# Kernel tuning notes

Measured on AMD Instinct MI355X. Metric: run time of the kernel, lower is better.

The kernel has to match this reference:

```python
"""Two layers of a chunk-causal hybrid streaming-encoder trunk (Hymba-style parallel head groups).

Per layer:
  x += W_o [ Retention_group(h) || StickBreaking_group(h) ],  h = RMSNorm(x), one combined input projection
  x += CrossAttn(RMSNorm(x), RMSNorm(mem))   (4 heads, QK-norm, 256 memory tokens)
  x += W_down relu(W_up RMSNorm(x))^2
Inputs: x (BATCH, SEQ, D_MODEL) f32, mem (BATCH, 256, D_MODEL) f32, per-layer weights stacked on a leading DEPTH axis.
Output: (BATCH, SEQ, D_MODEL).
"""
import jax, jax.numpy as jnp
from jax import lax

D_MODEL = 1024
BATCH = 8
SEQ = 2048
DEPTH = 2

CHUNK = 64
N_MEM = 256
D_MIX = D_MODEL
RET_HEADS = 4
RET_HD = 128
RET_WIDTH = RET_HEADS * RET_HD
SB_HEADS = 8
SB_HD = 64
SB_WIDTH = SB_HEADS * SB_HD
IN_COLS = 4 * RET_WIDTH + 3 * SB_WIDTH
X_HEADS = 4
X_HD = D_MODEL // X_HEADS
D_FF = 4 * D_MODEL
SB_BLOCK = 128
EPS = 1e-6
ROPE_BASE = 10000.0


def _rmsnorm(x, g):
    xf = x.astype(jnp.float32)
    y = xf * lax.rsqrt(jnp.mean(xf * xf, axis=-1, keepdims=True) + EPS)
    return (y * g.astype(jnp.float32)).astype(x.dtype)


def _rotary(x):
    s, hd = x.shape[1], x.shape[-1]
    half = hd // 2
    inv = 1.0 / (ROPE_BASE ** jnp.linspace(0.0, 1.0, half, dtype=jnp.float32))
    ang = jnp.arange(s, dtype=jnp.float32)[:, None] * inv[None, :]
    cos = jnp.cos(ang)[None, :, None, :]
    sin = jnp.sin(ang)[None, :, None, :]
    xf = x.astype(jnp.float32)
    x1, x2 = xf[..., :half], xf[..., half:]
    return jnp.concatenate([x1 * cos - x2 * sin, x1 * sin + x2 * cos], axis=-1).astype(x.dtype)


def _retention(q, k, v):
    """Chunkwise-recurrent multi-scale retention, chunk-causal.
    q, k, v: (B, S, H, d). Decay gamma_h = 1 - 2^(-5-h).
    Within a chunk: weight gamma^|i-j| (whole chunk visible); across chunks: gamma^(t-s) via recurrent state.
    Returns (B, S, H, d) float32."""
    b, s, h, d = q.shape
    nc = s // CHUNK
    f32 = jnp.float32
    log_gamma = jnp.log1p(-jnp.exp2(-5.0 - jnp.arange(h, dtype=f32)))
    qf = q.astype(f32).reshape(b, nc, CHUNK, h, d)
    kf = k.astype(f32).reshape(b, nc, CHUNK, h, d) * (d ** -0.5)
    vf = v.astype(f32).reshape(b, nc, CHUNK, h, d)
    idx = jnp.arange(CHUNK, dtype=f32)
    dist = jnp.abs(idx[:, None] - idx[None, :])
    dmask = jnp.exp(log_gamma[:, None, None] * dist)
    scores = jnp.einsum('bnihd,bnjhd->bnhij', qf, kf) * dmask
    o_intra = jnp.einsum('bnhij,bnjhe->bnihe', scores, vf)
    k_dec = jnp.exp(log_gamma[None, :] * (CHUNK - 1.0 - idx)[:, None])
    u = jnp.einsum('bnjhd,bnjhe->nbhde', kf * k_dec[:, :, None], vf)
    chunk_decay = jnp.exp(log_gamma * CHUNK)[None, :, None, None]

    def step(state, u_c):
        return state * chunk_decay + u_c, state

    _, s_before = lax.scan(step, jnp.zeros_like(u[0]), u)
    q_dec = jnp.exp(log_gamma[None, :] * (idx + 1.0)[:, None])
    o_inter = jnp.einsum('bnihd,nbhde->bnihe', qf * q_dec[:, :, None], s_before)
    return (o_intra + o_inter).reshape(b, s, h, d)


def _stick_breaking(q, k, v):
    """Stick-breaking attention, strictly causal per frame, no positional encoding.
    beta[t,s] = sigmoid(q_t.k_s/sqrt(d)); A[t,s] = beta[t,s] * prod_{s<j<t}(1-beta[t,j]) in log space.
    q, k, v: (B, S, H, d); swept in SB_BLOCK query blocks over keys [0, block end). Returns float32."""
    b, s, h, d = q.shape
    scale = d ** -0.5
    outs = []
    for blk in range(s // SB_BLOCK):
        q0 = blk * SB_BLOCK
        end = q0 + SB_BLOCK
        qb = q[:, q0:end].astype(jnp.float32)
        kb = k[:, :end].astype(jnp.float32)
        vb = v[:, :end].astype(jnp.float32)
        z = jnp.einsum('bthd,bshd->bhts', qb, kb) * scale
        t_idx = q0 + jnp.arange(SB_BLOCK)[:, None]
        s_idx = jnp.arange(end)[None, :]
        strict = s_idx < t_idx
        log_beta = jax.nn.log_sigmoid(z)
        log_1m = jnp.where(strict, jax.nn.log_sigmoid(-z), 0.0)
        after = lax.cumsum(log_1m, axis=3, reverse=True) - log_1m
        a = jnp.where(strict, jnp.exp(log_beta + after), 0.0)
        outs.append(jnp.einsum('bhts,bshd->bthd', a, vb))
    return jnp.concatenate(outs, axis=1)


def setup_inputs(seed: int = 0) -> dict:
    key = jax.random.key(seed)
    ks = jax.random.split(key, 20)
    f32 = jnp.float32

    def w(k, shape, fan_in, gain=1.0):
        return jax.random.normal(k, shape, f32) * (gain * fan_in ** -0.5)

    def g(k, shape):
        return 1.0 + 0.02 * jax.random.normal(k, shape, f32)

    return {
        "x": jax.random.normal(ks[0], (BATCH, SEQ, D_MODEL), f32),
        "mem": jax.random.normal(ks[1], (BATCH, N_MEM, D_MODEL), f32),
        "g_mix": g(ks[2], (DEPTH, D_MODEL)),
        "w_in": w(ks[3], (DEPTH, D_MODEL, IN_COLS), D_MODEL),
        "g_ret_out": g(ks[4], (DEPTH, RET_HEADS, RET_HD)),
        "g_sb_out": g(ks[5], (DEPTH, SB_WIDTH)),
        "w_mix_out": w(ks[6], (DEPTH, D_MIX, D_MODEL), D_MIX, 0.5),
        "g_cross": g(ks[7], (DEPTH, D_MODEL)),
        "g_mem": g(ks[8], (DEPTH, D_MODEL)),
        "w_xq": w(ks[9], (DEPTH, D_MODEL, D_MODEL), D_MODEL),
        "w_xkv": w(ks[10], (DEPTH, D_MODEL, 2 * D_MODEL), D_MODEL),
        "g_qn": g(ks[11], (DEPTH, X_HD)),
        "g_kn": g(ks[12], (DEPTH, X_HD)),
        "w_xo": w(ks[13], (DEPTH, D_MODEL, D_MODEL), D_MODEL, 0.5),
        "g_mlp": g(ks[14], (DEPTH, D_MODEL)),
        "w_up": w(ks[15], (DEPTH, D_MODEL, D_FF), D_MODEL),
        "w_down": w(ks[16], (DEPTH, D_FF, D_MODEL), D_FF, 0.5),
    }


def reference(x, mem, g_mix, w_in, g_ret_out, g_sb_out, w_mix_out, g_cross, g_mem,
              w_xq, w_xkv, g_qn, g_kn, w_xo, g_mlp, w_up, w_down):
    b, s, _ = x.shape
    m = mem.shape[1]
    splits = [RET_WIDTH, 2 * RET_WIDTH, 3 * RET_WIDTH, 4 * RET_WIDTH,
              4 * RET_WIDTH + SB_WIDTH, 4 * RET_WIDTH + 2 * SB_WIDTH]
    for l in range(DEPTH):
        h = _rmsnorm(x, g_mix[l])
        proj = h @ w_in[l]
        rq, rk, rv, rg, sq, sk, sv = jnp.split(proj, splits, axis=-1)
        rq = _rotary(rq.reshape(b, s, RET_HEADS, RET_HD))
        rk = _rotary(rk.reshape(b, s, RET_HEADS, RET_HD))
        rv = rv.reshape(b, s, RET_HEADS, RET_HD)
        o_ret = _rmsnorm(_retention(rq, rk, rv), g_ret_out[l])
        o_ret = o_ret.reshape(b, s, RET_WIDTH).astype(x.dtype) * jax.nn.silu(rg)
        o_sb = _stick_breaking(sq.reshape(b, s, SB_HEADS, SB_HD),
                               sk.reshape(b, s, SB_HEADS, SB_HD),
                               sv.reshape(b, s, SB_HEADS, SB_HD))
        o_sb = _rmsnorm(o_sb.reshape(b, s, SB_WIDTH), g_sb_out[l]).astype(x.dtype)
        x = x + jnp.concatenate([o_ret, o_sb], axis=-1) @ w_mix_out[l]

        hq = _rmsnorm(x, g_cross[l])
        mn = _rmsnorm(mem, g_mem[l])
        q = _rmsnorm((hq @ w_xq[l]).reshape(b, s, X_HEADS, X_HD), g_qn[l])
        kv = mn @ w_xkv[l]
        k, v = jnp.split(kv, 2, axis=-1)
        k = _rmsnorm(k.reshape(b, m, X_HEADS, X_HD), g_kn[l])
        v = v.reshape(b, m, X_HEADS, X_HD)
        sc = jnp.einsum('bthd,bmhd->bhtm', q, k).astype(jnp.float32) * (X_HD ** -0.5)
        p = jax.nn.softmax(sc, axis=-1).astype(v.dtype)
        o = jnp.einsum('bhtm,bmhd->bthd', p, v).reshape(b, s, D_MODEL)
        x = x + o @ w_xo[l]

        hm = _rmsnorm(x, g_mlp[l])
        x = x + jnp.square(jax.nn.relu(hm @ w_up[l])) @ w_down[l]
    return x
```

## Files before the change

kernel.hip:

```cpp
#include <hip/hip_runtime.h>
#include <hip/hip_cooperative_groups.h>
#include <cstdio>
#include <cstdint>
namespace cg = cooperative_groups;

#define LAS __attribute__((address_space(3)))
typedef unsigned short bf16;
typedef short bf16x8 __attribute__((ext_vector_type(8)));
typedef short s16x4 __attribute__((ext_vector_type(4)));
typedef float f32x2 __attribute__((ext_vector_type(2)));
typedef float f32x4 __attribute__((ext_vector_type(4)));
typedef float f32x16 __attribute__((ext_vector_type(16)));
typedef unsigned u32x2 __attribute__((ext_vector_type(2)));
typedef unsigned u32x4 __attribute__((ext_vector_type(4)));
typedef __bf16 bf16x2_t __attribute__((ext_vector_type(2)));

constexpr int T_TOK = 16384, DM = 1024, SEQ = 2048, NB = 8, NMEM = 256, MROWS = NB * NMEM, INC = 3584, FF = 4096;
constexpr float EPS = 1e-6f;
constexpr size_t MiB = 1u << 20;
constexpr size_t WS_W = 0, W_LAYER = 33 * MiB;
constexpr size_t WO_IN = 0, WO_MIX = 3584ull * 2048, WO_XQ = 4608ull * 2048, WO_XKV = 5632ull * 2048, WO_XO = 7680ull * 2048, WO_UP = 8704ull * 2048, WO_DOWN = 12800ull * 2048;
constexpr size_t WS_XB = 66 * MiB;
constexpr size_t WS_R1 = 98 * MiB;
constexpr size_t WS_O = WS_R1 + 32 * MiB;
// ... 184 lines not shown
    const char* cA = (const char*)g.A + (size_t)cur.pm * tstepA; const char* cB = (const char*)g.Bt + (size_t)cur.pn * tstepB;
    PG8_STAGE(PG8_SB(0, 0), cB, voffB); PG8_STAGE(PG8_SB(0, 1), cB + hstepB, voffB); PG8_STAGE(PG8_SA(0, 0), cA, voffA); PG8_STAGE(PG8_SA(0, 1), cA + hstepA, voffA);
    if (wr == 1) PG8_BAR;
    PG8_WAIT_V(2); PG8_BAR;
    PG8_STAGE(PG8_SB(1, 0), cB + kstep, voffB); PG8_STAGE(PG8_SA(1, 0), cA + kstep, voffA); PG8_STAGE(PG8_SB(1, 1), cB + hstepB + kstep, voffB);
    PG8_WAIT_V(6); PG8_BAR;
    for (;;) {
        const bool has_next = S.next(ui + 1, nxt);
        const char* nA = has_next ? (const char*)g.A + (size_t)nxt.pm * tstepA : cA; const char* nB = has_next ? (const char*)g.Bt + (size_t)nxt.pn * tstepB : cB;
        for (int t = 0; t < nt; t += 2) {
            const bool last = (t == nt - 2);
            const char* a1 = cA + PG8_AO(t + 1);
            const char* a2 = last ? nA : cA + PG8_AO(t + 2); const char* b2 = last ? nB : cB + (size_t)(t + 2) * kstep;
            const char* a3 = last ? nA + kstep : cA + PG8_AO(t + 3); const char* b3 = b2 + kstep;
            if constexpr (HOOK != 0) {
                if (t == tj) {
                    int fro = fr; asm volatile("" : "+v"(fro));
#pragma unroll
                    for (int ai = 0; ai < 2; ++ai)
#pragma unroll
                        for (int m = 0; m < 4; ++m) {
                            float rs;
                            if constexpr (HOOK == 2) rs = ((const LAS float*)(lds + MISC_OFF + 1024))[ai * HALF + wr * 64 + m * 16 + fro];
                            else { const int row = cur.pm * BM + ai * HALF + wr * 64 + m * 16 + fro;
                                const f32x4 s0 = *(const f32x4*)(g.hpart + (size_t)row * 8), s1 = *(const f32x4*)(g.hpart + (size_t)row * 8 + 4);
                                rs = rsqrtf((((s0[0] + s0[1]) + (s0[2] + s0[3])) + ((s1[0] + s1[1]) + (s1[2] + s1[3]))) * (1.0f / 512.0f) + EPS); }
#pragma unroll
                            for (int bj = 0; bj < 2; ++bj)
#pragma unroll
                                for (int n = 0; n < 2; ++n) acc[ai][bj][m][n] = acc[ai][bj][m][n] * rs;
                        }
                }
            }
            PG8_LDB(B0, 0, 0); PG8_LDB(B1, 0, 1); PG8_SCHED; PG8_LDA(At, 0, 0); PG8_STAGE(PG8_SA(1, 1), a1 + hstepA, voffA);
            PG8_WAIT_V(8); PG8_WAIT_L(0); PG8_BAR; PG8_MMA(0, 0, At, B0); PG8_MMA(0, 1, At, B1); PG8_BAR; PG8_SCHED;
            PG8_LDA(At, 0, 1); PG8_STAGE(PG8_SB(0, 0), b2, voffB); PG8_STAGE(PG8_SB(0, 1), b2 + hstepB, voffB); PG8_STAGE(PG8_SA(0, 0), a2, voffA);
            PG8_WAIT_V(8); PG8_WAIT_L(0); PG8_BAR; PG8_MMA(1, 0, At, B0); PG8_MMA(1, 1, At, B1); PG8_BAR; PG8_SCHED;
            PG8_LDB(B0, 1, 0); PG8_LDB(B1, 1, 1); PG8_SCHED; PG8_LDA(At, 1, 0); PG8_STAGE(PG8_SA(0, 1), a2 + hstepA, voffA);
            PG8_WAIT_V(8); PG8_WAIT_L(0); PG8_BAR; PG8_MMA(0, 0, At, B0); PG8_MMA(0, 1, At, B1); PG8_BAR; PG8_SCHED;
            PG8_LDA(At, 1, 1); PG8_STAGE(PG8_SB(1, 0), b3, voffB); PG8_STAGE(PG8_SB(1, 1), b3 + hstepB, voffB); PG8_STAGE(PG8_SA(1, 0), a3, voffA);
            PG8_WAIT_V(8); PG8_WAIT_L(0); PG8_BAR; PG8_MMA(1, 0, At, B0); PG8_MMA(1, 1, At, B1); PG8_BAR; PG8_SCHED;
        }
        if constexpr (ALIGN_EPI) { if (wr == 0) PG8_BAR; }
        E(acc, cur, wr, wc, fr, fq);
        if (!has_next) break;
#pragma unroll
        for (int a = 0; a < 2; ++a)
#pragma unroll
            for (int b = 0; b < 2; ++b)
#pragma unroll
                for (int m = 0; m < 4; ++m)
#pragma unroll
                    for (int n = 0; n < 2; ++n) acc[a][b][m][n] = (f32x4){0.f, 0.f, 0.f, 0.f};
        cur = nxt; cA = nA; cB = nB; ++ui;
        if constexpr (ALIGN_EPI) { if (wr == 1) PG8_BAR; }
    }
    PG8_WAIT_V(0);
    if constexpr (PUB) {
        Unit up; for (int i = 0; S.next(i, up); ++i) if (lane == 0) __hip_atomic_fetch_add(g.pub + 64 * up.pm, 1, __ATOMIC_RELAXED, __HIP_MEMORY_SCOPE_AGENT);
    }
    if constexpr (!ALIGN_EPI) { if (wr == 0) PG8_BAR; }
    PG8_BAR;
#undef PG8_AO
#undef PG8_SA
#undef PG8_SB
#undef PG8_STAGE
#undef PG8_LDA
#undef PG8_LDB
#undef PG8_MMA
#undef PG8_WAIT_V
#undef PG8_WAIT_L
#undef PG8_BAR
#undef PG8_SCHED
}
}

__device__ __forceinline__ void transpose_item(const float* W, int K, int N, bf16* WT, const float* g, bool permq, LAS float* scr, int item, int lane, int gk0 = 0, int krot = 0) {
    const int nblk = N / 64, kb = item / nblk, nb = item % nblk, k0 = 32 * kb, n0 = 64 * nb;
    const int kr = lane >> 4, nc = (lane & 15) * 4;
    f32x4 v[8];
#pragma unroll
    for (int i = 0; i < 8; ++i) v[i] = __builtin_nontemporal_load((const f32x4*)(W + (size_t)(k0 + 4 * i + kr) * N + n0 + nc));
    if (g && k0 >= gk0) {
#pragma unroll
        for (int i = 0; i < 8; ++i) v[i] = v[i] * g[k0 - gk0 + 4 * i + kr];
    }
#pragma unroll
    for (int i = 0; i < 8; ++i) { LAS float* d = scr + (4 * i + kr) * 66 + nc; *(LAS f32x2*)d = (f32x2){v[i][0], v[i][1]}; *(LAS f32x2*)(d + 2) = (f32x2){v[i][2], v[i][3]}; }
    asm volatile("s_waitcnt lgkmcnt(0)" ::: "memory");
    const int c = lane >> 4;
#pragma unroll
    for (int j = 0; j < 4; ++j) { const int n = (lane & 15) + 16 * j; const LAS float* s = scr + (8 * c) * 66 + n;
        u32x4 o; o.x = cvtpk(s[0 * 66], s[1 * 66]); o.y = cvtpk(s[2 * 66], s[3 * 66]); o.z = cvtpk(s[4 * 66], s[5 * 66]); o.w = cvtpk(s[6 * 66], s[7 * 66]);
        int nn = n0 + n;
        if (permq && nn < 1024) { const int hd = nn >> 7, i = nn & 127; nn = hd * 128 + (i < 64 ? 2 * i : 2 * (i - 64) + 1); }
        *(u32x4*)(WT + (size_t)nn * K + ((k0 + krot) & (K - 1)) + 8 * c) = o; }
    asm volatile("s_waitcnt lgkmcnt(0)" ::: "memory");
}
__device__ __forceinline__ void rows2_to_bf16(const float* xrow, bf16* orow, float* prow, int lane) {
    const f32x4* xr = (const f32x4*)xrow + lane;
    f32x4 v[8]; float s0 = 0.f, s1 = 0.f;
#pragma unroll
    for (int j = 0; j < 8; ++j) v[j] = __builtin_nontemporal_load(xr + 64 * j);
#pragma unroll
    for (int j = 0; j < 4; ++j) { s0 += (v[j][0] * v[j][0] + v[j][1] * v[j][1]) + (v[j][2] * v[j][2] + v[j][3] * v[j][3]); s1 += (v[j + 4][0] * v[j + 4][0] + v[j + 4][1] * v[j + 4][1]) + (v[j + 4][2] * v[j + 4][2] + v[j + 4][3] * v[j + 4][3]); }
#pragma unroll
    for (int o = 1; o < 64; o <<= 1) { s0 += __shfl_xor(s0, o); s1 += __shfl_xor(s1, o); }
    u32x2* o8 = (u32x2*)orow + lane;
#pragma unroll
    for (int j = 0; j < 8; ++j) { u32x2 w; w.x = cvtpk(v[j][0], v[j][1]); w.y = cvtpk(v[j][2], v[j][3]); o8[64 * j] = w; }
    if (lane < 2) prow[lane] = (lane == 0) ? s0 : s1;
}

#define MFMA32(a, b, c) __builtin_amdgcn_mfma_f32_32x32x16_bf16((a), (b), (c), 0, 0, 0)
typedef short v4i16_t __attribute__((ext_vector_type(4)));
__device__ __forceinline__ s16x4 vtr(const LAS unsigned char* p) { return __builtin_bit_cast(s16x4, __builtin_amdgcn_ds_read_tr16_b64_v4i16((LAS v4i16_t*)p)); }
#define PACK8(x, s) ((u32x4){cvtpk((x)[8 * (s)], (x)[8 * (s) + 1]), cvtpk((x)[8 * (s) + 2], (x)[8 * (s) + 3]), cvtpk((x)[8 * (s) + 4], (x)[8 * (s) + 5]), cvtpk((x)[8 * (s) + 6], (x)[8 * (s) + 7])})

template <bool MASK>
__device__ __forceinline__ void sb_block(f32x16& X, int kb, int t, int hi, float& carry) {
    float e[16], m[16];
#pragma unroll
    for (int r = 0; r < 16; ++r) {
        e[r] = __builtin_amdgcn_exp2f(fminf(X[r], 80.0f));
        m[r] = __builtin_amdgcn_rcpf(1.0f + e[r]);
        if (MASK) { if (!(kb + crow(r, hi) < t)) { m[r] = 1.0f; e[r] = 0.f; } }
    }
    float b[4], ob[4];
#pragma unroll
    for (int g = 0; g < 4; ++g) { b[g] = (m[4 * g] * m[4 * g + 1]) * (m[4 * g + 2] * m[4 * g + 3]); ob[g] = __shfl_xor(b[g], 32); }
    float run = carry;
#pragma unroll
    for (int g = 3; g >= 0; --g) {
        const float suf = (hi == 0) ? run * ob[g] : run;
        const float c3 = m[4 * g + 3] * suf, c2 = m[4 * g + 2] * c3, c1 = m[4 * g + 1] * c2, c0 = m[4 * g] * c1;
        X[4 * g + 3] = e[4 * g + 3] * c3; X[4 * g + 2] = e[4 * g + 2] * c2; X[4 * g + 1] = e[4 * g + 1] * c1; X[4 * g] = e[4 * g] * c0;
        run *= b[g] * ob[g];
    }
    carry = run;
}
__device__ __forceinline__ void ret_block(f32x16& X, int kb, int t, int hi, float lg2) {
#pragma unroll
    for (int r = 0; r < 16; ++r) { const float d = fabsf((float)(t - (kb + crow(r, hi)))); X[r] *= __builtin_amdgcn_exp2f(lg2 * d); }
}
__device__ __forceinline__ void ret_block_f(f32x16& X, float f, float g1, float g8) {
    float fj = f;
#pragma unroll
    for (int j = 0; j < 4; ++j) { float fi = fj;
#pragma unroll
        for (int i = 0; i < 4; ++i) { X[4 * j + i] *= fi; fi *= g1; }
        fj *= g8; }
}

__device__ __forceinline__ void glds16(const void* gsrc, unsigned lds_dst) { unsigned keep;
    asm volatile("s_mov_b32 %0, m0\n\ts_mov_b32 m0, %2\n\ts_nop 0\n\tglobal_load_lds_dwordx4 %1, off\n\ts_mov_b32 m0, %0" : "=&s"(keep) : "v"(gsrc), "s"(lds_dst) : "memory"); }

template <int HD, bool SB>
__device__ __forceinline__ void attn_unit(LAS unsigned char* lds, bf16* P, int b, int h, int qb, float lg2, const float* gret, float* sbpart) {
    constexpr int PITCH = INC, NS = HD / 16, ND = HD / 32, RB = HD * 2, NC = HD / 8, NC64 = HD / 32, KBYTES = 64 * RB;
    const int tid = tid_opaque(), lane = tid & 63, w = __builtin_amdgcn_readfirstlane(tid >> 6), r32 = lane & 31, hi = lane >> 5;
    const int qcol = SB ? 2048 + h * 64 : h * 128, kcol = SB ? 2560 + h * 64 : 512 + h * 128, vcol = SB ? 3072 + h * 64 : 1024 + h * 128;
    const size_t rowbase = (size_t)b * SEQ;
    const int q0 = qb * 256, tq = q0 + 32 * w + r32, wlo = q0 + 32 * w;
    bf16x8 qf[NS];
    { const bf16* qp = P + (rowbase + tq) * PITCH + qcol + hi * 8;
#pragma unroll
      for (int s = 0; s < NS; ++s) qf[s] = *(const bf16x8*)(qp + 16 * s); }
#pragma unroll
    for (int s = 0; s < NS; ++s) asm volatile("" : "+v"(qf[s]));
    f32x16 o[ND];
#pragma unroll
    for (int d = 0; d < ND; ++d)
#pragma unroll
        for (int r = 0; r < 16; ++r) o[d][r] = 0.f;
    float carry = SB ? 1.0f : 0.f;
    float g1 = 1.f, g8 = 1.f, c32 = 1.f;
    if (!SB) { g1 = __builtin_amdgcn_exp2f(-lg2); g8 = __builtin_amdgcn_exp2f(-8.0f * lg2); c32 = __builtin_amdgcn_exp2f(-32.0f * lg2); }
    const int NT = 4 * (qb + 1);
    constexpr int TILEB = 2 * KBYTES, PIECES = TILEB / 1024, PPW = PIECES / 8, RPP = 1024 / RB;
    const int rip = lane / NC, pos = lane % NC;
    const unsigned lds0 = (unsigned)(uintptr_t)lds;
#define AT_DMA(kt, slot) do { _Pragma("unroll") for (int i_ = 0; i_ < PPW; ++i_) { const int pc_ = w * PPW + i_, mat_ = pc_ / (PIECES / 2), pim_ = pc_ % (PIECES / 2), row_ = pim_ * RPP + rip; \
        const int c_ = mat_ ? ((((pos >> 2) ^ (row_ & (NC64 - 1))) << 2) | (pos & 3)) : (pos ^ (row_ & (NC - 1))); \
        glds16(P + (rowbase + 64 * (kt) + row_) * PITCH + (mat_ ? vcol : kcol) + 8 * c_, (unsigned)__builtin_amdgcn_readfirstlane((int)(lds0 + (slot) * TILEB + mat_ * KBYTES + pim_ * 1024))); } } while (0)
    __syncthreads();
#define AT_TILE(j) (SB ? NT - 1 - (j) : (j))
    AT_DMA(AT_TILE(0), 0); AT_DMA(AT_TILE(1), 1); AT_DMA(AT_TILE(2), 2);
    int cur = 0;
    const int blk = (lane >> 4) & 1, p4 = lane & 3, q4 = (lane & 15) >> 2;
    volatile LAS int* flg = (volatile LAS int*)(lds + MISC_OFF + 64);
    bool wdone = false;
    for (int j = 0; j < NT; ++j, cur = (cur + 1) & 3) {
        const int kt = AT_TILE(j);
        if (j + 2 < NT) { if (PPW == 2) asm volatile("s_waitcnt vmcnt(4)" ::: "memory"); else asm volatile("s_waitcnt vmcnt(8)" ::: "memory"); }
        else if (j + 1 < NT) { if (PPW == 2) asm volatile("s_waitcnt vmcnt(2)" ::: "memory"); else asm volatile("s_waitcnt vmcnt(4)" ::: "memory"); }
        else asm volatile("s_waitcnt vmcnt(0)" ::: "memory");
        if (SB && lane == 0) flg[(kt & 1) * 8 + w] = wdone ? 1 : 0;
        __syncthreads();
        if (SB) { const LAS int* f4 = (const LAS int*)(lds + MISC_OFF + 64 + (kt & 1) * 32); const int a0 = f4[0] & f4[1] & f4[2] & f4[3] & f4[4] & f4[5] & f4[6] & f4[7]; if (a0) break; }
        if (j + 3 < NT) AT_DMA(AT_TILE(j + 3), (cur + 3) & 3);
        const bool part = SB ? (64 * kt < wlo + 31 && !wdone) : (kt <= (wlo >> 6));
        if (part) {
            const LAS unsigned char* Kb = lds + cur * TILEB; const LAS unsigned char* Vb = Kb + KBYTES;
            f32x16 p0, p1;
#pragma unroll
            for (int r = 0; r < 16; ++r) { p0[r] = 0.f; p1[r] = 0.f; }
#pragma unroll
            for (int sb = 0; sb < NS / 4; ++sb) {
                bf16x8 kf0[4], kf1[4];
#pragma unroll
                for (int i = 0; i < 4; ++i) { const int c = 2 * (4 * sb + i) + hi;
                    kf0[i] = *(const LAS bf16x8*)(Kb + r32 * RB + ((c ^ (r32 & (NC - 1))) << 4));
                    kf1[i] = *(const LAS bf16x8*)(Kb + (32 + r32) * RB + ((c ^ (r32 & (NC - 1))) << 4)); }
                __builtin_amdgcn_sched_barrier(0);
#pragma unroll
                for (int i = 0; i < 4; ++i) { p0 = MFMA32(kf0[i], qf[4 * sb + i], p0); p1 = MFMA32(kf1[i], qf[4 * sb + i], p1); }
                __builtin_amdgcn_sched_barrier(0);
            }
            s16x4 vl[ND][4], vh[ND][4];
            if (SB) {
#pragma unroll
                for (int d0 = 0; d0 < ND; ++d0)
#pragma unroll
                    for (int ks = 0; ks < 4; ++ks) { const int rowA = 16 * ks + 4 * hi + q4, rowB = rowA + 8;
                        vl[d0][ks] = vtr(Vb + rowA * RB + ((d0 ^ (rowA & (NC64 - 1))) << 6) + 32 * blk + 8 * p4);
                        vh[d0][ks] = vtr(Vb + rowB * RB + ((d0 ^ (rowB & (NC64 - 1))) << 6) + 32 * blk + 8 * p4); }
                __builtin_amdgcn_sched_barrier(0);
            }
            if (SB) {
                if (64 * kt + 63 < wlo) { sb_block<false>(p1, 64 * kt + 32, tq, hi, carry); sb_block<false>(p0, 64 * kt, tq, hi, carry); }
                else { sb_block<true>(p1, 64 * kt + 32, tq, hi, carry); sb_block<true>(p0, 64 * kt, tq, hi, carry); }
                wdone = __all(carry < 1e-37f) != 0;
            } else if (kt == (wlo >> 6)) { ret_block(p1, 64 * kt + 32, tq, hi, lg2); ret_block(p0, 64 * kt, tq, hi, lg2); }
            else { const float f0 = __builtin_amdgcn_exp2f(lg2 * (float)(tq - 64 * kt - 4 * hi)); ret_block_f(p0, f0, g1, g8); ret_block_f(p1, f0 * c32, g1, g8); }
            bf16x8 pa[4];
            pa[0] = __builtin_bit_cast(bf16x8, PACK8(p0, 0)); pa[1] = __builtin_bit_cast(bf16x8, PACK8(p0, 1));
            pa[2] = __builtin_bit_cast(bf16x8, PACK8(p1, 0)); pa[3] = __builtin_bit_cast(bf16x8, PACK8(p1, 1));
#pragma unroll
            for (int ks = 0; ks < 4; ++ks) {
                if (!SB) {
                    const int rowA = 16 * ks + 4 * hi + q4, rowB = rowA + 8;
#pragma unroll
                    for (int d0 = 0; d0 < ND; ++d0) {
                        vl[d0][ks] = vtr(Vb + rowA * RB + ((d0 ^ (rowA & (NC64 - 1))) << 6) + 32 * blk + 8 * p4);
                        vh[d0][ks] = vtr(Vb + rowB * RB + ((d0 ^ (rowB & (NC64 - 1))) << 6) + 32 * blk + 8 * p4); }
                    __builtin_amdgcn_sched_barrier(0);
                }
#pragma unroll
                for (int d0 = 0; d0 < ND; ++d0) {
                    const bf16x8 vf = __builtin_shufflevector(vl[d0][ks], vh[d0][ks], 0, 1, 2, 3, 4, 5, 6, 7);
                    o[d0] = MFMA32(vf, pa[ks], o[d0]);
                }
                if (!SB) __builtin_amdgcn_sched_barrier(0);
            }
        }
    }
#undef AT_DMA
#undef AT_TILE
    asm volatile("s_waitcnt vmcnt(0)" ::: "memory");
    bf16* orow = P + (rowbase + wlo + r32) * PITCH + qcol + 4 * hi;
    float ss = 0.f;
#pragma unroll
    for (int d0 = 0; d0 < ND; ++d0)
#pragma unroll
        for (int r = 0; r < 16; ++r) ss += o[d0][r] * o[d0][r];
    ss += __shfl_xor(ss, 32);
    if (SB) {
        if (hi == 0) sbpart[(rowbase + wlo + r32) * 8 + h] = ss;
#pragma unroll
        for (int d0 = 0; d0 < ND; ++d0)
#pragma unroll
            for (int g = 0; g < 4; ++g) { u32x2 wv; wv.x = cvtpk(o[d0][4 * g], o[d0][4 * g + 1]); wv.y = cvtpk(o[d0][4 * g + 2], o[d0][4 * g + 3]); *(u32x2*)(orow + 32 * d0 + 8 * g) = wv; }
    } else {
        const float rs = rsqrtf(ss * (1.0f / 128.0f) + EPS);
        u32x2 gt[ND][4]; f32x4 gr[ND][4];
#pragma unroll
        for (int d0 = 0; d0 < ND; ++d0)
#pragma unroll
            for (int g = 0; g < 4; ++g) { gt[d0][g] = *(const u32x2*)(orow + 1536 + 32 * d0 + 8 * g); gr[d0][g] = *(const f32x4*)(gret + h * 128 + 32 * d0 + 8 * g + 4 * hi); }
#pragma unroll
        for (int d0 = 0; d0 < ND; ++d0)
#pragma unroll
            for (int g = 0; g < 4; ++g) {
                const f32x4 gg = gr[d0][g] * rs; u32x2 wv;
                wv.x = cvtpk(o[d0][4 * g] * gg[0] * bflo(gt[d0][g].x), o[d0][4 * g + 1] * gg[1] * bfhi(gt[d0][g].x));
                wv.y = cvtpk(o[d0][4 * g + 2] * gg[2] * bflo(gt[d0][g].y), o[d0][4 * g + 3] * gg[3] * bfhi(gt[d0][g].y));
                *(u32x2*)(orow + 32 * d0 + 8 * g) = wv;
            }
    }
}

__device__ __forceinline__ void sb_unit(LAS unsigned char* lds, bf16* P, int b, int h, int qb, float* sbpart) {
    constexpr int PITCH = INC, NS = 4, ND = 2, RB = 128;
    const int tid = tid_opaque(), lane = tid & 63, w = __builtin_amdgcn_readfirstlane(tid >> 6), r32 = lane & 31, hi = lane >> 5;
    const int qcol = 2048 + h * 64, kcol = 2560 + h * 64, vcol = 3072 + h * 64;
    const size_t rowbase = (size_t)b * SEQ;
    const int q0 = qb * 256, wlo = q0 + 32 * w, tq = wlo + r32;
    bf16x8 qf[NS];
    { const bf16* qp = P + (rowbase + tq) * PITCH + qcol + hi * 8;
#pragma unroll
      for (int s = 0; s < NS; ++s) qf[s] = *(const bf16x8*)(qp + 16 * s); }
#pragma unroll
    for (int s = 0; s < NS; ++s) asm volatile("" : "+v"(qf[s]));
    f32x16 o[ND];
#pragma unroll
    for (int d = 0; d < ND; ++d)
#pragma unroll
        for (int r = 0; r < 16; ++r) o[d][r] = 0.f;
    float carry = 1.0f;
    const unsigned wbase = (unsigned)(uintptr_t)lds + (unsigned)w * 16384u;
    const LAS unsigned char* wl = lds + w * 16384;
    const int rip = lane >> 3, pos = lane & 7;
#define SB_DMA(hb, slot) do { _Pragma("unroll") for (int pc_ = 0; pc_ < 8; ++pc_) { const int mat_ = pc_ >> 2, row_ = 8 * (pc_ & 3) + rip; \
        const int c_ = mat_ ? ((((pos >> 2) ^ (row_ & 1)) << 2) | (pos & 3)) : (pos ^ (row_ & 7)); \
        glds16(P + (rowbase + 32 * (hb) + row_) * PITCH + (mat_ ? vcol : kcol) + 8 * c_, (unsigned)__builtin_amdgcn_readfirstlane((int)(wbase + (slot) * 8192 + mat_ * 4096 + (pc_ & 3) * 1024))); } } while (0)
    const int hb0 = wlo >> 5;
    __syncthreads();
    SB_DMA(hb0, 0);
    const int blk = (lane >> 4) & 1, p4 = lane & 3, q4 = (lane & 15) >> 2;
    int sl = 0;
    for (int hb = hb0; hb >= 0; --hb, sl ^= 1) {
        if (hb > 0) { SB_DMA(hb - 1, sl ^ 1); asm volatile("s_waitcnt vmcnt(8)" ::: "memory"); }
        else asm volatile("s_waitcnt vmcnt(0)" ::: "memory");
        const LAS unsigned char* Kb = wl + sl * 8192; const LAS unsigned char* Vb = Kb + 4096;
        f32x16 p;
#pragma unroll
        for (int r = 0; r < 16; ++r) p[r] = 0.f;
        bf16x8 kf[NS];
#pragma unroll
        for (int s = 0; s < NS; ++s) kf[s] = *(const LAS bf16x8*)(Kb + r32 * RB + (((2 * s + hi) ^ (r32 & 7)) << 4));
        s16x4 vl[ND][2], vh[ND][2];
#pragma unroll
        for (int d0 = 0; d0 < ND; ++d0)
#pragma unroll
            for (int ks = 0; ks < 2; ++ks) { const int rowA = 16 * ks + 4 * hi + q4, rowB = rowA + 8;
                vl[d0][ks] = vtr(Vb + rowA * RB + ((d0 ^ (rowA & 1)) << 6) + 32 * blk + 8 * p4);
                vh[d0][ks] = vtr(Vb + rowB * RB + ((d0 ^ (rowB & 1)) << 6) + 32 * blk + 8 * p4); }
#pragma unroll
        for (int s = 0; s < NS; ++s) p = MFMA32(kf[s], qf[s], p);
        if (32 * hb + 31 < wlo) sb_block<false>(p, 32 * hb, tq, hi, carry); else sb_block<true>(p, 32 * hb, tq, hi, carry);
        bf16x8 pa[2];
        pa[0] = __builtin_bit_cast(bf16x8, PACK8(p, 0)); pa[1] = __builtin_bit_cast(bf16x8, PACK8(p, 1));
#pragma unroll
        for (int ks = 0; ks < 2; ++ks)
#pragma unroll
            for (int d0 = 0; d0 < ND; ++d0) {
                const bf16x8 vf = __builtin_shufflevector(vl[d0][ks], vh[d0][ks], 0, 1, 2, 3, 4, 5, 6, 7);
                o[d0] = MFMA32(vf, pa[ks], o[d0]);
            }
        if (__all(carry < 1e-37f)) break;
    }
#undef SB_DMA
    asm volatile("s_waitcnt vmcnt(0)" ::: "memory");
    bf16* orow = P + (rowbase + wlo + r32) * PITCH + qcol + 4 * hi;
    float ss = 0.f;
#pragma unroll
    for (int d0 = 0; d0 < ND; ++d0)
#pragma unroll
        for (int r = 0; r < 16; ++r) ss += o[d0][r] * o[d0][r];
    ss += __shfl_xor(ss, 32);
    if (hi == 0) sbpart[(rowbase + wlo + r32) * 8 + h] = ss;
#pragma unroll
    for (int d0 = 0; d0 < ND; ++d0)
#pragma unroll
        for (int g = 0; g < 4; ++g) { u32x2 wv; wv.x = cvtpk(o[d0][4 * g], o[d0][4 * g + 1]); wv.y = cvtpk(o[d0][4 * g + 2], o[d0][4 * g + 3]); *(u32x2*)(orow + 32 * d0 + 8 * g) = wv; }
}

__device__ __forceinline__ void xattn_unit(LAS unsigned char* lds, const bf16* Q, const bf16* KV, const float* qpart, bf16* O, int b, int h, int tb) {
    const int tid = tid_opaque(), lane = tid & 63, w = __builtin_amdgcn_readfirstlane(tid >> 6), r32 = lane & 31, hi = lane >> 5;
    const size_t Rw = (size_t)b * SEQ + tb * 256 + 32 * w, R = Rw + r32;
    const bf16* kvb = KV + (size_t)b * NMEM * 2048 + h * 256;
    const unsigned ldsb = (unsigned)(uintptr_t)lds; const int rip = lane >> 5, pos = lane & 31;
    __syncthreads();
#pragma unroll
    for (int i = 0; i < 16; ++i) { const int pim = w * 16 + i, row = 2 * pim + rip, c = pos ^ (row & 31);
        glds16(kvb + (size_t)row * 2048 + c * 8, (unsigned)__builtin_amdgcn_readfirstlane((int)(ldsb + pim * 1024))); }
    asm volatile("s_waitcnt vmcnt(0)" ::: "memory");
    __syncthreads();
    const bf16* qp = Q + R * DM + h * 256 + hi * 8;
    const f32x4 qq = *(const f32x4*)(qpart + R * 16 + h * 4);
    const float rq = rsqrtf(((qq[0] + qq[1]) + (qq[2] + qq[3])) * (1.0f / 256.0f) + EPS);
    float l = 0.f; bf16x8 pa[8][2];
#pragma unroll
    for (int half = 0; half < 2; ++half) {
        f32x16 p[4];
#pragma unroll
        for (int kb = 0; kb < 4; ++kb)
#pragma unroll
            for (int r = 0; r < 16; ++r) p[kb][r] = 0.f;
#pragma unroll
        for (int s = 0; s < 16; ++s) {
            const bf16x8 qf = *(const bf16x8*)(qp + 16 * s); const int c = 2 * s + hi;
#pragma unroll
            for (int kb = 0; kb < 4; ++kb) { const bf16x8 kf = *(const LAS bf16x8*)(lds + (128 * half + 32 * kb + r32) * 512 + ((c ^ r32) << 4)); p[kb] = MFMA32(kf, qf, p[kb]); }
        }
        if (half == 1) {
            asm volatile("s_waitcnt lgkmcnt(0)" ::: "memory");
            __syncthreads();
#pragma unroll
            for (int i = 0; i < 16; ++i) { const int pim = w * 16 + i, row = 2 * pim + rip, c = (((pos >> 2) ^ (row & 7)) << 2) | (pos & 3);
                glds16(kvb + 1024 + (size_t)row * 2048 + c * 8, (unsigned)__builtin_amdgcn_readfirstlane((int)(ldsb + pim * 1024))); __builtin_amdgcn_sched_barrier(0); }
        }
#pragma unroll
        for (int kb = 0; kb < 4; ++kb) {
#pragma unroll
            for (int r = 0; r < 16; ++r) { const float e = __builtin_amdgcn_exp2f(p[kb][r] * rq); l += e; p[kb][r] = e; }
            pa[4 * half + kb][0] = __builtin_bit_cast(bf16x8, PACK8(p[kb], 0)); pa[4 * half + kb][1] = __builtin_bit_cast(bf16x8, PACK8(p[kb], 1));
        }
    }
    l += __shfl_xor(l, 32);
    const float rl = 1.0f / l;
    asm volatile("s_waitcnt vmcnt(0)" ::: "memory");
    __syncthreads();
    const int blk = (lane >> 4) & 1, p4 = lane & 3, q4 = (lane & 15) >> 2;
    bf16* op = O + R * DM + h * 256 + 4 * hi;
#pragma unroll
    for (int dp = 0; dp < 4; ++dp) {
        f32x16 oa[2], ob[2];
#pragma unroll
        for (int e = 0; e < 2; ++e)
#pragma unroll
            for (int r = 0; r < 16; ++r) { oa[e][r] = 0.f; ob[e][r] = 0.f; }
#pragma unroll
        for (int ks = 0; ks < 16; ks += 2) {
            s16x4 lo[2][2], hh[2][2];
#pragma unroll
            for (int kk = 0; kk < 2; ++kk) { const int rowA = 16 * (ks + kk) + 4 * hi + q4, rowB = rowA + 8;
#pragma unroll
                for (int e = 0; e < 2; ++e) { const int d0 = 2 * dp + e;
                    lo[kk][e] = vtr(lds + rowA * 512 + ((d0 ^ (rowA & 7)) << 6) + 32 * blk + 8 * p4);
                    hh[kk][e] = vtr(lds + rowB * 512 + ((d0 ^ (rowB & 7)) << 6) + 32 * blk + 8 * p4); } }
#pragma unroll
            for (int e = 0; e < 2; ++e) {
                oa[e] = MFMA32(__builtin_shufflevector(lo[0][e], hh[0][e], 0, 1, 2, 3, 4, 5, 6, 7), pa[ks >> 1][0], oa[e]);
                ob[e] = MFMA32(__builtin_shufflevector(lo[1][e], hh[1][e], 0, 1, 2, 3, 4, 5, 6, 7), pa[ks >> 1][1], ob[e]);
            }
        }
#pragma unroll
        for (int e = 0; e < 2; ++e)
#pragma unroll
            for (int g = 0; g < 4; ++g) {
                u32x2 wv; wv.x = cvtpk((oa[e][4 * g] + ob[e][4 * g]) * rl, (oa[e][4 * g + 1] + ob[e][4 * g + 1]) * rl); wv.y = cvtpk((oa[e][4 * g + 2] + ob[e][4 * g + 2]) * rl, (oa[e][4 * g + 3] + ob[e][4 * g + 3]) * rl);
                *(u32x2*)(op + 32 * (2 * dp + e) + 8 * g) = wv; }
    }
}

#define XB_TMO      128
#define XB_XCNT(j)  (256  + 64 * (j))
#define XB_XSUB(j)  (1280 + 64 * (j))
#define XB_XGEN(j)  (2304 + 64 * (j))
#define XB_TOP      3328
#define XB_TOPGEN   3392
#define XCD_BAR_WORDS 3456
#define XB_SPIN_CAP (1u << 18)

__device__ __forceinline__ unsigned xb_ld(unsigned* p)              { return __hip_atomic_load(p, __ATOMIC_RELAXED, __HIP_MEMORY_SCOPE_AGENT); }
__device__ __forceinline__ unsigned xb_add(unsigned* p, unsigned v) { return __hip_atomic_fetch_add(p, v, __ATOMIC_RELAXED, __HIP_MEMORY_SCOPE_AGENT); }
__device__ __forceinline__ unsigned xb_xcc_id() { return (unsigned)__builtin_amdgcn_s_getreg((3 << 11) | 20) & 0xFu; }
#define XB_SPIN(cond, bar) do { unsigned _sp = 0; while (cond) { __builtin_amdgcn_s_sleep(1); \
    if ((++_sp & 255u) == 0u) { if (xb_ld(&(bar)[XB_TMO])) break; if (_sp > XB_SPIN_CAP) { atomicAdd(&(bar)[XB_TMO], 1u); break; } } } } while (0)

struct XcdBarrier {
    unsigned* bar; unsigned x;
    volatile LAS unsigned* st;
};

__device__ __forceinline__ XcdBarrier xcd_barrier_post(unsigned* bar, volatile LAS unsigned* st) {
    XcdBarrier b; b.bar = bar; b.x = xb_xcc_id(); b.st = st;
    if (threadIdx.x == 0) (void)xb_add(&bar[XB_XCNT(b.x)], 1u);
    return b;
}
__device__ __forceinline__ void xcd_barrier_complete(unsigned* bar, unsigned x, unsigned& nloc, unsigned& nx) {
    const unsigned G = gridDim.x * gridDim.y * gridDim.z;
    unsigned sum, cnt, mine, sp = 0u;
    for (;;) {
        sum = 0u; cnt = 0u; mine = 0u;
#pragma unroll
        for (unsigned j = 0; j < 16; ++j) { const unsigned c = xb_ld(&bar[XB_XCNT(j)]); sum += c; cnt += (c > 0u) ? 1u : 0u; mine = (j == x) ? c : mine; }
        if (sum == G) break;
        __builtin_amdgcn_s_sleep(1);
        if ((++sp & 255u) == 0u) { if (xb_ld(&bar[XB_TMO])) break; if (sp > XB_SPIN_CAP) { atomicAdd(&bar[XB_TMO], 1u); break; } }
    }
    nloc = mine > 0u ? mine : 1u; nx = cnt > 0u ? cnt : 1u;
}

__device__ __forceinline__ void xcd_barrier(const XcdBarrier& b) {
    asm volatile("s_waitcnt vmcnt(0)" ::: "memory");
    __syncthreads();
    if (threadIdx.x == 0) {
        unsigned* bar = b.bar;
        __builtin_amdgcn_s_waitcnt(0);
        unsigned nloc = b.st[0], nx = b.st[1];
        if (nloc == 0u) { xcd_barrier_complete(bar, b.x, nloc, nx); b.st[0] = nloc; b.st[1] = nx; }
        const unsigned old = xb_add(&bar[XB_XSUB(b.x)], 1u);
        const unsigned gen = old / nloc;
        if (old + 1u == (gen + 1u) * nloc) {
            __builtin_amdgcn_fence(__ATOMIC_RELEASE, "agent");
            asm volatile("s_waitcnt vmcnt(0)" ::: "memory");
            const unsigned og = xb_add(&bar[XB_TOP], 1u);
            const unsigned tg = og / nx;
            if (og + 1u == (tg + 1u) * nx) xb_add(&bar[XB_TOPGEN], 1u);
            else XB_SPIN(xb_ld(&bar[XB_TOPGEN]) == tg, bar);
            __builtin_amdgcn_fence(__ATOMIC_ACQUIRE, "agent");
            xb_add(&bar[XB_XGEN(b.x)], 1u);
            asm volatile("s_waitcnt vmcnt(0)" ::: "memory");
        } else {
            XB_SPIN(xb_ld(&bar[XB_XGEN(b.x)]) == gen, bar);
            __builtin_amdgcn_fence(__ATOMIC_ACQUIRE, "agent");
            asm volatile("s_waitcnt vmcnt(0)" ::: "memory");
        }
    }
    __syncthreads();
}

struct Args { const float* in[17]; float* out; unsigned char* ws; };
typedef const __attribute__((address_space(4))) Args* cargs_t;
__device__ __forceinline__ cargs_t get_args() { cargs_t p = (cargs_t)__builtin_amdgcn_kernarg_segment_ptr(); asm volatile("" : "+s"(p)); return p; }
#define PHASE_VARS cargs_t A = get_args(); unsigned char* ws = A->ws; const int tid = tid_opaque(), lane = tid & 63, wave = __builtin_amdgcn_readfirstlane(tid >> 6), G = gridDim.x, bx = blockIdx.x, gw = bx * 8 + wave, NGW = G * 8; (void)lane; (void)gw; (void)NGW; (void)ws
#define P_XB ((bf16*)(ws + WS_XB))
#define P_R1 ((bf16*)(ws + WS_R1))
#define P_O ((bf16*)(ws + WS_O))
#define P_KV ((bf16*)(ws + WS_KV))
#define P_MEMB ((bf16*)(ws + WS_MEMB))
#define P_XSS(slot) ((float*)(ws + WS_XSS) + (size_t)(slot) * T_TOK)
#define P_QPART ((float*)(ws + WS_QPART))
#define P_KPART ((float*)(ws + WS_KPART))
#define P_MSS ((float*)(ws + WS_MSS))
#define P_CTR ((int*)(ws + WS_CTR))
#define P_WL(l) ((const bf16*)(ws + WS_W + (size_t)(l) * W_LAYER))

__global__ void __launch_bounds__(512, 2) hymba_fwd(Args a_unused) {
    extern __shared__ __attribute__((aligned(16))) unsigned char lds_raw[];
    LAS unsigned char* lds = (LAS unsigned char*)lds_raw;
    cg::grid_group grid = cg::this_grid();
    if (threadIdx.x < 8) ((volatile LAS unsigned*)(lds + MISC_OFF + 128))[threadIdx.x] = 0u;
    __syncthreads();
    { cargs_t A0 = get_args(); (void)xcd_barrier_post((unsigned*)(A0->ws + WS_BAR), (volatile LAS unsigned*)(lds + MISC_OFF + 128)); }
    if (gridDim.x == 0x7fffffffu) grid.sync();
#define GRID_SYNC() do { XcdBarrier b_; b_.bar = (unsigned*)(get_args()->ws + WS_BAR); b_.x = xb_xcc_id(); b_.st = (volatile LAS unsigned*)(lds + MISC_OFF + 128); xcd_barrier(b_); } while (0)

    {
        PHASE_VARS;
        LAS float* scr = (LAS float*)(lds + wave * 16384);
        constexpr int I_IN = 32 * (INC / 64), I_SQ = 32 * 16, I_KV = 32 * 32, I_UP = 32 * 64, I_DN = 128 * 16;
        constexpr int PER_LAYER = I_IN + 3 * I_SQ + I_KV + I_UP + I_DN;
        for (int it = gw; it < 2 * PER_LAYER; it += NGW) {
            const int itr = 2 * PER_LAYER - 1 - it;
            const int l = itr / PER_LAYER; int r = itr % PER_LAYER;
            bf16* wl = (bf16*)(ws + WS_W + (size_t)l * W_LAYER);
            if (r < I_IN) { transpose_item(A->in[3] + (size_t)l * DM * INC, DM, INC, wl + WO_IN / 2, A->in[2] + l * DM, true, scr, r, lane); continue; } r -= I_IN;
            if (r < I_SQ) { transpose_item(A->in[6] + (size_t)l * DM * DM, DM, DM, wl + WO_MIX / 2, A->in[5] + l * 512, false, scr, r, lane, 512, 512); continue; } r -= I_SQ;
            if (r < I_SQ) { transpose_item(A->in[9] + (size_t)l * DM * DM, DM, DM, wl + WO_XQ / 2, A->in[7] + l * DM, false, scr, r, lane); continue; } r -= I_SQ;
            if (r < I_KV) { transpose_item(A->in[10] + (size_t)l * DM * 2048, DM, 2048, wl + WO_XKV / 2, A->in[8] + l * DM, false, scr, r, lane); continue; } r -= I_KV;
            if (r < I_SQ) { transpose_item(A->in[13] + (size_t)l * DM * DM, DM, DM, wl + WO_XO / 2, nullptr, false, scr, r, lane); continue; } r -= I_SQ;
            if (r < I_UP) { transpose_item(A->in[15] + (size_t)l * DM * FF, DM, FF, wl + WO_UP / 2, A->in[14] + l * DM, false, scr, r, lane); continue; } r -= I_UP;
            transpose_item(A->in[16] + (size_t)l * FF * DM, FF, DM, wl + WO_DOWN / 2, nullptr, false, scr, r, lane);
        }
        const float* x_in = A->in[0]; const float* mem = A->in[1];
        for (int m = 2 * gw; m < T_TOK; m += 2 * NGW) rows2_to_bf16(x_in + (size_t)m * DM, P_XB + (size_t)m * DM, P_XSS(0) + m, lane);
        for (int m = 2 * gw; m < MROWS; m += 2 * NGW) rows2_to_bf16(mem + (size_t)m * DM, P_MEMB + (size_t)m * DM, P_MSS + m, lane);
        if (bx == 0 && tid < 16) P_CTR[tid] = 0;
    }
    GRID_SYNC();

    for (int l = 0; l < 2; ++l) {
        asm volatile("" : "+s"(l));
        {
            PHASE_VARS;
            pg8::Gemm g{P_XB, P_WL(l) + WO_IN / 2, T_TOK, INC, DM, DM, 1 << 30, 0l, nullptr}; pg8::StaticOrder S; S.init(T_TOK, INC, G, bx);
            pg8::EpiB<pg8::EM_PROJ> E{P_R1, INC, P_XSS(3 * l), nullptr};
            pg8::gemm_phase(lds, g, S, E);
        }
        {
            PHASE_VARS;
            pg8::Gemm g2{P_MEMB, P_WL(l) + WO_XKV / 2, MROWS, 2048, DM, DM, 1 << 30, 0l, nullptr}; pg8::StaticOrder S2; S2.init(MROWS, 2048, G, G - 1 - bx);
            pg8::EpiB<pg8::EM_KV> E2{P_KV, 2048, P_MSS, P_KPART};
            pg8::gemm_phase(lds, g2, S2, E2);
        }
        GRID_SYNC();
        {
            PHASE_VARS;
            const float* gqn = A->in[11] + l * 256; const float* gkn = A->in[12] + l * 256;
            bf16* kv = P_KV; const float* kpart = P_KPART;
            for (int it = gw; it < MROWS * 4; it += NGW) {
                const int row = it >> 2, hh = it & 3;
                const f32x4 kp = *(const f32x4*)(kpart + (size_t)row * 16 + hh * 4);
                const float rk = rsqrtf(((kp[0] + kp[1]) + (kp[2] + kp[3])) * (1.0f / 256.0f) + EPS) * (0.0625f * 1.4426950408889634f);
                u32x2* p = (u32x2*)(kv + (size_t)row * 2048 + hh * 256) + lane;
                const u32x2 v = *p; const f32x4 g1 = *((const f32x4*)gqn + lane), g2 = *((const f32x4*)gkn + lane);
                u32x2 o; o.x = cvtpk(bflo(v.x) * rk * g1[0] * g2[0], bfhi(v.x) * rk * g1[1] * g2[1]); o.y = cvtpk(bflo(v.y) * rk * g1[2] * g2[2], bfhi(v.y) * rk * g1[3] * g2[3]);
                *p = o;
            }
        }
        {
            PHASE_VARS;
            volatile LAS int* misc = (volatile LAS int*)(lds + MISC_OFF);
// ... 97 lines not shown
```

Measured before the change: 1.154 ms.

## Widen attention output stores via permlane32 swap and defer cross-attn V prefetch

Attention epilogues in the retention, stick-breaking and cross-attention units now exchange packed bf16 pairs between lane halves with permlane32_swap, so each lane issues 16-byte stores instead of 8-byte ones. The aim is fewer, wider global write instructions. Separately, the cross-attention second-half KV DMA no longer runs inside the score loop behind its own barrier; it is issued after the softmax row sum. That removes one barrier in the loop but gives up overlapping the V load with the exp/pack work.

```diff
diff --git a/kernel.hip b/kernel.hip
--- a/kernel.hip
+++ b/kernel.hip
@@ -360,6 +360,11 @@
         fj *= g8; }
 }
 
+__device__ __forceinline__ u32x4 widen_pair(u32x2 a, u32x2 b) {
+    const auto s0 = __builtin_amdgcn_permlane32_swap(a.x, b.x, false, false);
+    const auto s1 = __builtin_amdgcn_permlane32_swap(a.y, b.y, false, false);
+    return (u32x4){s0[0], s1[0], s0[1], s1[1]};
+}
 __device__ __forceinline__ void glds16(const void* gsrc, unsigned lds_dst) { unsigned keep;
     asm volatile("s_mov_b32 %0, m0\n\ts_mov_b32 m0, %2\n\ts_nop 0\n\tglobal_load_lds_dwordx4 %1, off\n\ts_mov_b32 m0, %0" : "=&s"(keep) : "v"(gsrc), "s"(lds_dst) : "memory"); }
 
@@ -478,7 +483,8 @@
 #pragma unroll
         for (int d0 = 0; d0 < ND; ++d0)
 #pragma unroll
-            for (int g = 0; g < 4; ++g) { u32x2 wv; wv.x = cvtpk(o[d0][4 * g], o[d0][4 * g + 1]); wv.y = cvtpk(o[d0][4 * g + 2], o[d0][4 * g + 3]); *(u32x2*)(orow + 32 * d0 + 8 * g) = wv; }
+            for (int k = 0; k < 2; ++k) { u32x2 wa, wb; wa.x = cvtpk(o[d0][8 * k], o[d0][8 * k + 1]); wa.y = cvtpk(o[d0][8 * k + 2], o[d0][8 * k + 3]); wb.x = cvtpk(o[d0][8 * k + 4], o[d0][8 * k + 5]); wb.y = cvtpk(o[d0][8 * k + 6], o[d0][8 * k + 7]);
+                *(u32x4*)(orow + 32 * d0 + 16 * k + 4 * hi) = widen_pair(wa, wb); }
     } else {
         const float rs = rsqrtf(ss * (1.0f / 128.0f) + EPS);
         u32x2 gt[ND][4]; f32x4 gr[ND][4];
@@ -489,11 +495,13 @@
 #pragma unroll
         for (int d0 = 0; d0 < ND; ++d0)
 #pragma unroll
-            for (int g = 0; g < 4; ++g) {
-                const f32x4 gg = gr[d0][g] * rs; u32x2 wv;
-                wv.x = cvtpk(o[d0][4 * g] * gg[0] * bflo(gt[d0][g].x), o[d0][4 * g + 1] * gg[1] * bfhi(gt[d0][g].x));
-                wv.y = cvtpk(o[d0][4 * g + 2] * gg[2] * bflo(gt[d0][g].y), o[d0][4 * g + 3] * gg[3] * bfhi(gt[d0][g].y));
-                *(u32x2*)(orow + 32 * d0 + 8 * g) = wv;
+            for (int k = 0; k < 2; ++k) {
+                u32x2 wv[2];
+#pragma unroll
+                for (int gi = 0; gi < 2; ++gi) { const int g = 2 * k + gi; const f32x4 gg = gr[d0][g] * rs;
+                    wv[gi].x = cvtpk(o[d0][4 * g] * gg[0] * bflo(gt[d0][g].x), o[d0][4 * g + 1] * gg[1] * bfhi(gt[d0][g].x));
+                    wv[gi].y = cvtpk(o[d0][4 * g + 2] * gg[2] * bflo(gt[d0][g].y), o[d0][4 * g + 3] * gg[3] * bfhi(gt[d0][g].y)); }
+                *(u32x4*)(orow + 32 * d0 + 16 * k + 4 * hi) = widen_pair(wv[0], wv[1]);
             }
     }
 }
@@ -571,7 +579,8 @@
 #pragma unroll
     for (int d0 = 0; d0 < ND; ++d0)
 #pragma unroll
-        for (int g = 0; g < 4; ++g) { u32x2 wv; wv.x = cvtpk(o[d0][4 * g], o[d0][4 * g + 1]); wv.y = cvtpk(o[d0][4 * g + 2], o[d0][4 * g + 3]); *(u32x2*)(orow + 32 * d0 + 8 * g) = wv; }
+        for (int k = 0; k < 2; ++k) { u32x2 wa, wb; wa.x = cvtpk(o[d0][8 * k], o[d0][8 * k + 1]); wa.y = cvtpk(o[d0][8 * k + 2], o[d0][8 * k + 3]); wb.x = cvtpk(o[d0][8 * k + 4], o[d0][8 * k + 5]); wb.y = cvtpk(o[d0][8 * k + 6], o[d0][8 * k + 7]);
+            *(u32x4*)(orow + 32 * d0 + 16 * k + 4 * hi) = widen_pair(wa, wb); }
 }
 
 __device__ __forceinline__ void xattn_unit(LAS unsigned char* lds, const bf16* Q, const bf16* KV, const float* qpart, bf16* O, int b, int h, int tb) {
@@ -602,13 +611,6 @@
 #pragma unroll
             for (int kb = 0; kb < 4; ++kb) { const bf16x8 kf = *(const LAS bf16x8*)(lds + (128 * half + 32 * kb + r32) * 512 + ((c ^ r32) << 4)); p[kb] = MFMA32(kf, qf, p[kb]); }
         }
-        if (half == 1) {
-            asm volatile("s_waitcnt lgkmcnt(0)" ::: "memory");
-            __syncthreads();
-#pragma unroll
-            for (int i = 0; i < 16; ++i) { const int pim = w * 16 + i, row = 2 * pim + rip, c = (((pos >> 2) ^ (row & 7)) << 2) | (pos & 3);
-                glds16(kvb + 1024 + (size_t)row * 2048 + c * 8, (unsigned)__builtin_amdgcn_readfirstlane((int)(ldsb + pim * 1024))); __builtin_amdgcn_sched_barrier(0); }
-        }
 #pragma unroll
         for (int kb = 0; kb < 4; ++kb) {
 #pragma unroll
@@ -618,6 +620,10 @@
     }
     l += __shfl_xor(l, 32);
     const float rl = 1.0f / l;
+    __syncthreads();
+#pragma unroll
+    for (int i = 0; i < 16; ++i) { const int pim = w * 16 + i, row = 2 * pim + rip, c = (((pos >> 2) ^ (row & 7)) << 2) | (pos & 3);
+        glds16(kvb + 1024 + (size_t)row * 2048 + c * 8, (unsigned)__builtin_amdgcn_readfirstlane((int)(ldsb + pim * 1024))); }
     asm volatile("s_waitcnt vmcnt(0)" ::: "memory");
     __syncthreads();
     const int blk = (lane >> 4) & 1, p4 = lane & 3, q4 = (lane & 15) >> 2;
@@ -647,9 +653,12 @@
 #pragma unroll
         for (int e = 0; e < 2; ++e)
 #pragma unroll
-            for (int g = 0; g < 4; ++g) {
-                u32x2 wv; wv.x = cvtpk((oa[e][4 * g] + ob[e][4 * g]) * rl, (oa[e][4 * g + 1] + ob[e][4 * g + 1]) * rl); wv.y = cvtpk((oa[e][4 * g + 2] + ob[e][4 * g + 2]) * rl, (oa[e][4 * g + 3] + ob[e][4 * g + 3]) * rl);
-                *(u32x2*)(op + 32 * (2 * dp + e) + 8 * g) = wv; }
+            for (int k = 0; k < 2; ++k) {
+                u32x2 wv[2];
+#pragma unroll
+                for (int gi = 0; gi < 2; ++gi) { const int g = 2 * k + gi;
+                    wv[gi].x = cvtpk((oa[e][4 * g] + ob[e][4 * g]) * rl, (oa[e][4 * g + 1] + ob[e][4 * g + 1]) * rl); wv[gi].y = cvtpk((oa[e][4 * g + 2] + ob[e][4 * g + 2]) * rl, (oa[e][4 * g + 3] + ob[e][4 * g + 3]) * rl); }
+                *(u32x4*)(op + 32 * (2 * dp + e) + 16 * k + 4 * hi) = widen_pair(wv[0], wv[1]); }
     }
 }
 
```

New measurement: 1.140 ms. Within noise of the previous version (-1.1%).
